# Optimization experiments

Measured on AMD Instinct MI355X. Metric: run time of the kernel, lower is better.

## Reference

```python
"""Hybrid bidirectional encoder trunk: two interleaved layers.

Layer i uses token mixer (i mod 2): 0 -> multi-head latent attention (MLA, low-rank
compressed q / kv with a decoupled shared rotary key), 1 -> grouped-query attention
(GQA) with per-head QK RMSNorm and 2-D axial rotary positions. In every layer the
active token mixer runs in parallel with a 4-head cross-attention head group into
256 memory tokens; both groups read ONE combined input projection and are merged by
concatenation into ONE output projection. Each layer then applies a dense SwiGLU FFN.
All attention is bidirectional (no masks).

Inputs:  x (BATCH, SEQ, D_MODEL) float32, mem (BATCH, 256, D_MODEL) float32, weights.
Output:  (BATCH, SEQ, D_MODEL)
"""
import jax, jax.numpy as jnp
from jax import lax

D_MODEL = 1024
BATCH = 8
SEQ = 8192
DEPTH = 2

GRID_W = 64
ROPE_THETA = 10000.0
Q_BLOCK = 128
EPS = 1e-6
N_MIXERS = 2

N_MEM = 256
MEM_HEADS = 4
MEM_HEAD_DIM = 128
MEM_W = MEM_HEADS * MEM_HEAD_DIM

MLA_HEADS = 8
MLA_Q_RANK = 384
MLA_KV_RANK = 256
MLA_NOPE = 128
MLA_ROPE = 64
MLA_V = 128
MLA_IN_W = MLA_Q_RANK + MLA_KV_RANK + MLA_ROPE

GQA_HEADS = 8
GQA_KV_HEADS = 2
GQA_HEAD_DIM = 128
GQA_Q_W = GQA_HEADS * GQA_HEAD_DIM
GQA_KV_W = GQA_KV_HEADS * GQA_HEAD_DIM
GQA_IN_W = GQA_Q_W + 2 * GQA_KV_W

MIX_W = MLA_HEADS * MLA_V + MEM_W

D_FF = -(-8 * D_MODEL // (3 * 256)) * 256


def _rmsnorm(x, g):
    x32 = x.astype(jnp.float32)
    y = x32 * lax.rsqrt(jnp.mean(x32 * x32, axis=-1, keepdims=True) + EPS)
    return (y * g.astype(jnp.float32)).astype(x.dtype)


def _axial_rope_tables(seq, dim, dtype):
    """cos/sin for 2-D axial rotary: first dim/2 dims -> row, last dim/2 -> column."""
    rows = seq // GRID_W
    row = jnp.repeat(jnp.arange(rows, dtype=jnp.float32), GRID_W)
    col = jnp.tile(jnp.arange(GRID_W, dtype=jnp.float32), rows)
    axis_dim = dim // 2
    inv = ROPE_THETA ** (-jnp.arange(0, axis_dim, 2, dtype=jnp.float32) / axis_dim)
    ang_r = row[:, None] * inv
    ang_c = col[:, None] * inv
    tabs = (jnp.cos(ang_r), jnp.sin(ang_r), jnp.cos(ang_c), jnp.sin(ang_c))
    return tuple(t[:, None, :].astype(dtype) for t in tabs)


def _rope_1d(x, cos, sin):
    x1, x2 = jnp.split(x, 2, axis=-1)
    return jnp.concatenate([x1 * cos - x2 * sin, x2 * cos + x1 * sin], axis=-1)


def _apply_axial_rope(x, tabs):
    cos_r, sin_r, cos_c, sin_c = tabs
    xr, xc = jnp.split(x, 2, axis=-1)
    return jnp.concatenate([_rope_1d(xr, cos_r, sin_r), _rope_1d(xc, cos_c, sin_c)], axis=-1)


def _blocked_attention(q_parts, k_parts, v, scale):
    """Bidirectional softmax attention swept over 128-query blocks.

    q_parts: list of (B,S,H,d_i); k_parts: list of (B,S,Hk,d_i) or (B,S,d_i) (shared over heads);
    v: (B,S,Hk,Dv); H = Hk * G, query head h uses kv head h // G. Returns (B,S,H,Dv).
    """
    B, S, Hk, Dv = v.shape
    H = q_parts[0].shape[2]
    G = H // Hk
    nb = S // Q_BLOCK
    qb = tuple(q.reshape(B, nb, Q_BLOCK, Hk, G, q.shape[-1]).transpose(1, 0, 2, 3, 4, 5)
               for q in q_parts)

    def one_block(qs):
        s = None
        for qp, kp in zip(qs, k_parts):
            eq = 'bqkgd,bskd->bkgqs' if kp.ndim == 4 else 'bqkgd,bsd->bkgqs'
            t = jnp.einsum(eq, qp, kp, preferred_element_type=jnp.float32)
            s = t if s is None else s + t
        p = jax.nn.softmax(s * scale, axis=-1).astype(v.dtype)
        return jnp.einsum('bkgqs,bskd->bqkgd', p, v)

    out = lax.map(one_block, qb)
    return out.transpose(1, 0, 2, 3, 4, 5).reshape(B, S, H, Dv)


def _mla_mixer(p, q_a_norm, w_q_b, kv_a_norm, w_kv_b, q_norm, k_norm, rope):
    B, S, _ = p.shape
    c_q = p[..., :MLA_Q_RANK]
    c_kv = p[..., MLA_Q_RANK:MLA_Q_RANK + MLA_KV_RANK]
    k_pe = p[..., MLA_Q_RANK + MLA_KV_RANK:]
    q = (_rmsnorm(c_q, q_a_norm) @ w_q_b).reshape(B, S, MLA_HEADS, MLA_NOPE + MLA_ROPE)
    kv = (_rmsnorm(c_kv, kv_a_norm) @ w_kv_b).reshape(B, S, MLA_HEADS, MLA_NOPE + MLA_V)
    q_nope = _rmsnorm(q[..., :MLA_NOPE], q_norm[:MLA_NOPE])
    q_pe = _apply_axial_rope(_rmsnorm(q[..., MLA_NOPE:], q_norm[MLA_NOPE:]), rope)
    k_nope = _rmsnorm(kv[..., :MLA_NOPE], k_norm[:MLA_NOPE])
    v = kv[..., MLA_NOPE:]
    k_pe = _apply_axial_rope(_rmsnorm(k_pe, k_norm[MLA_NOPE:])[:, :, None, :], rope)[:, :, 0, :]
    out = _blocked_attention([q_nope, q_pe], [k_nope, k_pe], v,
                             (MLA_NOPE + MLA_ROPE) ** -0.5)
    return out.reshape(B, S, MLA_HEADS * MLA_V)


def _gqa_mixer(p, q_norm, k_norm, rope):
    B, S, _ = p.shape
    q = p[..., :GQA_Q_W].reshape(B, S, GQA_HEADS, GQA_HEAD_DIM)
    k = p[..., GQA_Q_W:GQA_Q_W + GQA_KV_W].reshape(B, S, GQA_KV_HEADS, GQA_HEAD_DIM)
    v = p[..., GQA_Q_W + GQA_KV_W:].reshape(B, S, GQA_KV_HEADS, GQA_HEAD_DIM)
    q = _apply_axial_rope(_rmsnorm(q, q_norm), rope)
    k = _apply_axial_rope(_rmsnorm(k, k_norm), rope)
    out = _blocked_attention([q], [k], v, GQA_HEAD_DIM ** -0.5)
    return out.reshape(B, S, GQA_Q_W)


def _memory_attention(q, mem_n, w_kv, q_norm, k_norm):
    B, S, _ = q.shape
    M = mem_n.shape[1]
    q = _rmsnorm(q.reshape(B, S, MEM_HEADS, MEM_HEAD_DIM), q_norm)
    kv = (mem_n @ w_kv).reshape(B, M, 2, MEM_HEADS, MEM_HEAD_DIM)
    k = _rmsnorm(kv[:, :, 0], k_norm)
    v = kv[:, :, 1]
    s = jnp.einsum('bqhd,bmhd->bhqm', q, k, preferred_element_type=jnp.float32)
    p = jax.nn.softmax(s * (MEM_HEAD_DIM ** -0.5), axis=-1).astype(v.dtype)
    return jnp.einsum('bhqm,bmhd->bqhd', p, v).reshape(B, S, MEM_W)


def _swiglu(h, w_gate_up, w_down):
    gu = h @ w_gate_up
    g, u = gu[..., :D_FF], gu[..., D_FF:]
    return (jax.nn.silu(g) * u) @ w_down


def setup_inputs(seed: int = 0) -> dict:
    key = jax.random.key(seed)
    ks = iter(jax.random.split(key, 32))
    n_mla = (DEPTH + 1) // 2
    n_gqa = DEPTH // 2

    def w(shape, fan_in):
        return jax.random.normal(next(ks), shape, jnp.float32) * (fan_in ** -0.5)

    def gain(shape):
        return 1.0 + 0.05 * jax.random.normal(next(ks), shape, jnp.float32)

    return {
        "x": jax.random.normal(next(ks), (BATCH, SEQ, D_MODEL), jnp.float32),
        "mem": jax.random.normal(next(ks), (BATCH, N_MEM, D_MODEL), jnp.float32),
        "mem_norm": gain((D_MODEL,)),
        "norm_mix": gain((DEPTH, D_MODEL)),
        "norm_ffn": gain((DEPTH, D_MODEL)),
        "w_out": w((DEPTH, MIX_W, D_MODEL), MIX_W),
        "w_mem_kv": w((DEPTH, D_MODEL, 2 * MEM_W), D_MODEL),
        "memq_norm": gain((DEPTH, MEM_HEAD_DIM)),
        "memk_norm": gain((DEPTH, MEM_HEAD_DIM)),
        "w_gate_up": w((DEPTH, D_MODEL, 2 * D_FF), D_MODEL),
        "w_down": w((DEPTH, D_FF, D_MODEL), D_FF),
        "mla_w_in": w((n_mla, D_MODEL, MLA_IN_W + MEM_W), D_MODEL),
        "mla_q_a_norm": gain((n_mla, MLA_Q_RANK)),
        "mla_w_q_b": w((n_mla, MLA_Q_RANK, MLA_HEADS * (MLA_NOPE + MLA_ROPE)), MLA_Q_RANK),
        "mla_kv_a_norm": gain((n_mla, MLA_KV_RANK)),
        "mla_w_kv_b": w((n_mla, MLA_KV_RANK, MLA_HEADS * (MLA_NOPE + MLA_V)), MLA_KV_RANK),
        "mla_q_norm": gain((n_mla, MLA_NOPE + MLA_ROPE)),
        "mla_k_norm": gain((n_mla, MLA_NOPE + MLA_ROPE)),
        "gqa_w_in": w((n_gqa, D_MODEL, GQA_IN_W + MEM_W), D_MODEL),
        "gqa_q_norm": gain((n_gqa, GQA_HEAD_DIM)),
        "gqa_k_norm": gain((n_gqa, GQA_HEAD_DIM)),
    }


def reference(x, mem, mem_norm, norm_mix, norm_ffn, w_out, w_mem_kv, memq_norm, memk_norm,
              w_gate_up, w_down, mla_w_in, mla_q_a_norm, mla_w_q_b, mla_kv_a_norm, mla_w_kv_b,
              mla_q_norm, mla_k_norm, gqa_w_in, gqa_q_norm, gqa_k_norm):
    S = x.shape[1]
    rope_mla = _axial_rope_tables(S, MLA_ROPE, x.dtype)
    rope_gqa = _axial_rope_tables(S, GQA_HEAD_DIM, x.dtype)
    mem_n = _rmsnorm(mem, mem_norm)
    for i in range(DEPTH):
        j = i // N_MIXERS
        h = _rmsnorm(x, norm_mix[i])
        if i % N_MIXERS == 0:
            proj = h @ mla_w_in[j]
            mix = _mla_mixer(proj[..., :MLA_IN_W], mla_q_a_norm[j], mla_w_q_b[j],
                             mla_kv_a_norm[j], mla_w_kv_b[j], mla_q_norm[j], mla_k_norm[j],
                             rope_mla)
            q_mem = proj[..., MLA_IN_W:]
        else:
            proj = h @ gqa_w_in[j]
            mix = _gqa_mixer(proj[..., :GQA_IN_W], gqa_q_norm[j], gqa_k_norm[j], rope_gqa)
            q_mem = proj[..., GQA_IN_W:]
        mem_out = _memory_attention(q_mem, mem_n, w_mem_kv[i], memq_norm[i], memk_norm[i])
        x = x + jnp.concatenate([mix, mem_out], axis=-1) @ w_out[i]
        x = x + _swiglu(_rmsnorm(x, norm_ffn[i]), w_gate_up[i], w_down[i])
    return x
```

## Files before the change

kernel.hip:

```cpp
#include <hip/hip_runtime.h>
#include <hip/hip_cooperative_groups.h>
#include <cstdio>
#include <cstdint>
namespace cg = cooperative_groups;

#ifndef MK_ONE_LAUNCH
#define MK_ONE_LAUNCH 1
#endif

typedef unsigned short bf16_t;
typedef short bf16x8 __attribute__((ext_vector_type(8)));
typedef short s16x4 __attribute__((ext_vector_type(4)));
typedef float f32x4 __attribute__((ext_vector_type(4)));
typedef float f32x16 __attribute__((ext_vector_type(16)));
typedef unsigned u32x4 __attribute__((ext_vector_type(4)));
typedef unsigned u32x2 __attribute__((ext_vector_type(2)));
#define LAS __attribute__((address_space(3)))

constexpr int NTOK = 65536, SEQ = 8192, DM = 1024, DFF = 2816, NMEMROWS = 2048;
constexpr float EPS = 1e-6f;
constexpr float LOG2_THETA = 13.287712379549449f;
constexpr float INV2PI = 0.15915494309189535f;
constexpr size_t MiB = 1ull << 20;
constexpr size_t WS_WT_IN0 = 0;
constexpr size_t WS_WT_QB = WS_WT_IN0 + 1280ull * 1024 * 2;
constexpr size_t WS_WT_KVB = WS_WT_QB + 1536ull * 384 * 2;
constexpr size_t WS_WT_OUT = WS_WT_KVB + 2048ull * 256 * 2;
constexpr size_t WS_WT_MEMKV = WS_WT_OUT + 2ull * 1024 * 1536 * 2;
constexpr size_t WS_WT_GU = WS_WT_MEMKV + 2ull * 1024 * 1024 * 2;
constexpr size_t WS_WT_DN = WS_WT_GU + 2ull * 5632 * 1024 * 2;
constexpr size_t WS_WT_IN1 = WS_WT_DN + 2ull * 1024 * 2816 * 2;
constexpr size_t WS_WT_END = WS_WT_IN1 + 2048ull * 1024 * 2;
static_assert(WS_WT_END <= 56 * MiB, "weights region");
constexpr size_t WS_MEMN = 56 * MiB;
constexpr size_t WS_MEMKV = 60 * MiB;
constexpr size_t WS_BAR = 70 * MiB;
constexpr size_t WS_HM = 72 * MiB;
constexpr size_t WS_R = 264 * MiB;
constexpr size_t WS_Q = WS_R + 160 * MiB;
constexpr size_t WS_KV = WS_Q + 192 * MiB;
constexpr size_t WS_END = WS_KV + 256 * MiB;

struct Params { const float* in[21]; float* out; unsigned char* ws; int ph_lo, ph_hi; };

__device__ __forceinline__ float bf2f(bf16_t v) { return __uint_as_float(((unsigned)v) << 16); }
__device__ __forceinline__ bf16_t f2bf(float f) { unsigned u = __float_as_uint(f); u += 0x7FFFu + ((u >> 16) & 1u); return (bf16_t)(u >> 16); }
__device__ __forceinline__ unsigned cvtpk(float lo, float hi) { unsigned r; asm volatile("v_cvt_pk_bf16_f32 %0, %1, %2" : "=v"(r) : "v"(lo), "v"(hi)); return r; }
__device__ __forceinline__ float wave_sum(float v) {
#pragma unroll
  for (int o = 32; o > 0; o >>= 1) v += __shfl_xor(v, o, 64);
  return v;
}

__device__ __forceinline__ int opaque_tid() { int t = threadIdx.x; asm volatile("" : "+v"(t)); return t; }

namespace pg8 {
constexpr int BM = 256, BK = 64, HALF = 128, HTB = HALF * BK * 2, STAGE_BYTES = 8 * HTB, NXCD = 8, WGM = 8;
__device__ __forceinline__ int lds_byte(int r, int c) { const int st = (r >> 4) * 2 + (c >> 5), rr = r & 15, cc = c & 31, ob = rr * 64 + cc * 2; return st * 1024 + (ob ^ (((ob >> 9) & 1) << 5)); }
__device__ __forceinline__ void stage_rc(int b, int& R, int& C) { const int st = b / 1024, sb = b % 1024, swz = sb ^ (((sb >> 9) & 1) << 5); R = (st >> 1) * 16 + swz / 64; C = (st & 1) * 32 + (swz % 64) / 2; }
__device__ __forceinline__ int perm32(int rho) { const int n = rho >> 4, i = rho & 15; return 8 * (i >> 2) + 4 * n + (i & 3); }
struct Unit { int pm, pn; };
struct Gemm { const bf16_t* A; const bf16_t* Bt; int M, N, K, lda; };
struct StaticOrder {
  int nM, nN, nwg, G, c;
  __device__ void init(int M, int N, int G_, int c_) { nM = M / BM; nN = N / BM; nwg = nM * nN; G = G_; c = c_; }
  __device__ bool next(int i, Unit& u) const {
    const long L = (long)i * G + c; if (L >= nwg) return false;
    int wgid = (int)L; { const int q = nwg / NXCD, r = nwg % NXCD, xcd = wgid % NXCD, off = wgid / NXCD; wgid = (xcd < r ? xcd * (q + 1) : r * (q + 1) + (xcd - r) * q) + off; }
    const int nig = WGM * nN, gid = wgid / nig, fm = gid * WGM, gsz = (nM - fm) < WGM ? (nM - fm) : WGM;
    u.pm = fm + ((wgid % nig) % gsz); u.pn = (wgid % nig) / gsz; return true;
  }
};

struct EpiBf16 {
  static constexpr bool PERM = true;
  bf16_t* O; int ldc;
  __device__ __forceinline__ void operator()(const f32x4 (&acc)[2][2][4][2], const Unit& u, int wr, int wc, int fr, int fq) const {
    const int row0 = u.pm * BM + wr * 64 + fr, col0 = u.pn * BM + wc * 32 + 8 * fq;
#pragma unroll
    for (int ai = 0; ai < 2; ++ai)
#pragma unroll
      for (int m = 0; m < 4; ++m) { bf16_t* rowp = O + (size_t)(row0 + ai * HALF + m * 16) * ldc + col0;
#pragma unroll
        for (int bj = 0; bj < 2; ++bj) { const f32x4 v0 = acc[ai][bj][m][0], v1 = acc[ai][bj][m][1];
          u32x4 w; w.x = cvtpk(v0[0], v0[1]); w.y = cvtpk(v0[2], v0[3]); w.z = cvtpk(v1[0], v1[1]); w.w = cvtpk(v1[2], v1[3]);
          *(u32x4*)(rowp + bj * HALF) = w; } }
  }
};
struct EpiResF32 {
  static constexpr bool PERM = false;
  float* out; const float* res;
  __device__ __forceinline__ void operator()(const f32x4 (&acc)[2][2][4][2], const Unit& u, int wr, int wc, int fr, int fq) const {
    const int row0 = u.pm * BM + wr * 64 + fr, col0 = u.pn * BM + wc * 32 + 4 * fq;
#pragma unroll
    for (int ai = 0; ai < 2; ++ai)
#pragma unroll
      for (int m = 0; m < 4; ++m) { const size_t off = (size_t)(row0 + ai * HALF + m * 16) * DM + col0;
#pragma unroll
        for (int bj = 0; bj < 2; ++bj)
#pragma unroll
          for (int n = 0; n < 2; ++n) { const f32x4 r = *(const f32x4*)(res + off + bj * HALF + n * 16); *(f32x4*)(out + off + bj * HALF + n * 16) = r + acc[ai][bj][m][n]; } }
  }
};
struct EpiSwiGLU {
  static constexpr bool PERM = true;
  bf16_t* O;
  __device__ __forceinline__ void operator()(const f32x4 (&acc)[2][2][4][2], const Unit& u, int wr, int wc, int fr, int fq) const {
    const int row0 = u.pm * BM + wr * 64 + fr, col0 = u.pn * HALF + wc * 32 + 8 * fq;
#pragma unroll
    for (int ai = 0; ai < 2; ++ai)
#pragma unroll
      for (int m = 0; m < 4; ++m) { bf16_t* rowp = O + (size_t)(row0 + ai * HALF + m * 16) * DFF + col0;
        float y[8];
#pragma unroll
        for (int n = 0; n < 2; ++n)
#pragma unroll
          for (int j = 0; j < 4; ++j) { const float g = acc[ai][0][m][n][j], up = acc[ai][1][m][n][j];
            const float e = __builtin_amdgcn_exp2f(-g * 1.4426950408889634f);
            y[n * 4 + j] = g * __builtin_amdgcn_rcpf(1.0f + e) * up; }
        u32x4 w; w.x = cvtpk(y[0], y[1]); w.y = cvtpk(y[2], y[3]); w.z = cvtpk(y[4], y[5]); w.w = cvtpk(y[6], y[7]);
        *(u32x4*)rowp = w; }
  }
};

template <class Epi>
__device__ __forceinline__ void gemm_phase(LAS unsigned char* lds, const Gemm g, const StaticOrder& S, const Epi& E) {
  const int tid = opaque_tid(), wid = __builtin_amdgcn_readfirstlane(tid >> 6), lane = tid & 63, wr = wid >> 2, wc = wid & 3, fr = lane & 15, fq = lane >> 4;
  const int K = g.K, nt = K / BK, lda = g.lda;
  unsigned voffA[2], voffB[2];
#pragma unroll
  for (int i = 0; i < 2; ++i) { int R, C; stage_rc(tid * 16 + i * 8192, R, C); const int Rb = Epi::PERM ? ((R & ~31) + perm32(R & 31)) : R;
    voffA[i] = (unsigned)(R * lda + C) * 2u; voffB[i] = (unsigned)(Rb * K + C) * 2u; }
  const size_t kstep = (size_t)(BK * 2);
  const size_t hstepA = (size_t)HALF * lda * 2, hstepB = (size_t)HALF * K * 2;
  const size_t tstepA = 2 * hstepA, tstepB = 2 * hstepB;
  const unsigned ldsw = (unsigned)wid * 1024u;
  const int aoff = lds_byte(wr * 64 + fr, fq * 8), boff = lds_byte(wc * 32 + fr, fq * 8);
#define PG8_SA(b, h) (((b) * 2 + (h)) * HTB)
#define PG8_SB(b, h) ((4 + (b) * 2 + (h)) * HTB)
#define PG8_STAGE(bufoff, gbase, voff) do { _Pragma("unroll") for (int _i = 0; _i < 2; ++_i) \
    __builtin_amdgcn_global_load_lds((const unsigned*)((const char*)(gbase) + (voff)[_i]), (LAS unsigned*)(lds + (bufoff) + ldsw + _i * 8192), 16, 0, 0); } while (0)
#define PG8_LDA(dst, b, h) do { _Pragma("unroll") for (int m = 0; m < 4; ++m) _Pragma("unroll") for (int k = 0; k < 2; ++k) dst[m][k] = *(const LAS bf16x8*)(lds + PG8_SA(b, h) + aoff + m * 2048 + k * 1024); } while (0)
#define PG8_LDB(dst, b, h) do { _Pragma("unroll") for (int n = 0; n < 2; ++n) _Pragma("unroll") for (int k = 0; k < 2; ++k) dst[n][k] = *(const LAS bf16x8*)(lds + PG8_SB(b, h) + boff + n * 2048 + k * 1024); } while (0)
#define PG8_MMA(ai, bj, At, Bt) do { __builtin_amdgcn_s_setprio(1); _Pragma("unroll") for (int m = 0; m < 4; ++m) _Pragma("unroll") for (int n = 0; n < 2; ++n) _Pragma("unroll") for (int k = 0; k < 2; ++k) \
    acc[ai][bj][m][n] = __builtin_amdgcn_mfma_f32_16x16x32_bf16(Bt[n][k], At[m][k], acc[ai][bj][m][n], 0, 0, 0); __builtin_amdgcn_s_setprio(0); } while (0)
#define PG8_WAIT_V(n) asm volatile("s_waitcnt vmcnt(" #n ")" ::: "memory")
#define PG8_WAIT_L(n) asm volatile("s_waitcnt lgkmcnt(" #n ")" ::: "memory")
#define PG8_BAR __builtin_amdgcn_s_barrier()
#define PG8_SCHED __builtin_amdgcn_sched_barrier(0)
  Unit cur, nxt; int ui = 0;
  if (!S.next(0, cur)) return;
  f32x4 acc[2][2][4][2];
#pragma unroll
  for (int a = 0; a < 2; ++a)
#pragma unroll
    for (int b = 0; b < 2; ++b)
#pragma unroll
      for (int m = 0; m < 4; ++m)
#pragma unroll
        for (int n = 0; n < 2; ++n) acc[a][b][m][n] = (f32x4){0.f, 0.f, 0.f, 0.f};
  bf16x8 At[4][2], B0[2][2], B1[2][2];
  const char* cA = (const char*)g.A + (size_t)cur.pm * tstepA; const char* cB = (const char*)g.Bt + (size_t)cur.pn * tstepB;
  PG8_STAGE(PG8_SB(0, 0), cB, voffB); PG8_STAGE(PG8_SA(0, 0), cA, voffA); PG8_STAGE(PG8_SB(0, 1), cB + hstepB, voffB); PG8_STAGE(PG8_SA(0, 1), cA + hstepA, voffA);
  if (wr == 1) PG8_BAR;
  PG8_WAIT_V(4); PG8_BAR;
  PG8_STAGE(PG8_SB(1, 0), cB + kstep, voffB); PG8_STAGE(PG8_SA(1, 0), cA + kstep, voffA); PG8_STAGE(PG8_SB(1, 1), cB + hstepB + kstep, voffB);
  PG8_WAIT_V(6); PG8_BAR;
  for (;;) {
    const bool has_next = S.next(ui + 1, nxt);
    const char* nA = has_next ? (const char*)g.A + (size_t)nxt.pm * tstepA : cA; const char* nB = has_next ? (const char*)g.Bt + (size_t)nxt.pn * tstepB : cB;
    for (int t = 0; t < nt; t += 2) {
      const bool last = (t == nt - 2);
      const char* a1 = cA + (size_t)(t + 1) * kstep;
      const char* a2 = last ? nA : cA + (size_t)(t + 2) * kstep; const char* b2 = last ? nB : cB + (size_t)(t + 2) * kstep;
      const char* a3 = a2 + kstep; const char* b3 = b2 + kstep;
      PG8_LDB(B0, 0, 0); PG8_SCHED; PG8_LDA(At, 0, 0); PG8_STAGE(PG8_SA(1, 1), a1 + hstepA, voffA);
      PG8_WAIT_L(8); PG8_BAR; PG8_WAIT_L(0); PG8_MMA(0, 0, At, B0); PG8_BAR; PG8_SCHED;
      PG8_LDB(B1, 0, 1); PG8_STAGE(PG8_SB(0, 0), b2, voffB);
      PG8_BAR; PG8_WAIT_L(0); PG8_MMA(0, 1, At, B1); PG8_BAR;
      PG8_LDA(At, 0, 1); PG8_STAGE(PG8_SA(0, 0), a2, voffA);
      PG8_BAR; PG8_WAIT_L(0); PG8_MMA(1, 0, At, B0); PG8_BAR; PG8_SCHED;
      PG8_STAGE(PG8_SB(0, 1), b2 + hstepB, voffB);
      PG8_WAIT_V(6); PG8_BAR; PG8_MMA(1, 1, At, B1); PG8_BAR;
      PG8_LDB(B0, 1, 0); PG8_SCHED; PG8_LDA(At, 1, 0); PG8_STAGE(PG8_SA(0, 1), a2 + hstepA, voffA);
      PG8_WAIT_L(8); PG8_BAR; PG8_WAIT_L(0); PG8_MMA(0, 0, At, B0); PG8_BAR; PG8_SCHED;
      PG8_LDB(B1, 1, 1); PG8_STAGE(PG8_SB(1, 0), b3, voffB);
      PG8_BAR; PG8_WAIT_L(0); PG8_MMA(0, 1, At, B1); PG8_BAR;
      PG8_LDA(At, 1, 1); PG8_STAGE(PG8_SA(1, 0), a3, voffA);
      PG8_BAR; PG8_WAIT_L(0); PG8_MMA(1, 0, At, B0); PG8_BAR; PG8_SCHED;
      PG8_STAGE(PG8_SB(1, 1), b3 + hstepB, voffB);
      PG8_WAIT_V(6); PG8_BAR; PG8_MMA(1, 1, At, B1); PG8_BAR;
    }
    E(acc, cur, wr, wc, fr, fq);
    if (!has_next) break;
#pragma unroll
    for (int a = 0; a < 2; ++a)
#pragma unroll
      for (int b = 0; b < 2; ++b)
#pragma unroll
        for (int m = 0; m < 4; ++m)
// ... 317 lines not shown
#define XB_SPIN(cond, bar) do { unsigned _sp = 0; while (cond) { __builtin_amdgcn_s_sleep(1); \
    if ((++_sp & 255u) == 0u) { if (xb_ld(&(bar)[XB_TMO])) break; if (_sp > XB_SPIN_CAP) { atomicAdd(&(bar)[XB_TMO], 1u); break; } } } } while (0)
struct XcdBarrier { unsigned* bar; unsigned x; volatile LAS unsigned* st; };
__device__ __forceinline__ XcdBarrier xcd_barrier_post(unsigned* bar, volatile LAS unsigned* st) {
  XcdBarrier b; b.bar = bar; b.x = xb_xcc_id(); b.st = st;
  if (threadIdx.x == 0) (void)xb_add(&bar[XB_XCNT(b.x)], 1u);
  return b;
}
__device__ __forceinline__ void xcd_barrier_complete(unsigned* bar, unsigned x, unsigned& nloc, unsigned& nx) {
  const unsigned G = gridDim.x * gridDim.y * gridDim.z;
  unsigned sum, cnt, mine, sp = 0u;
  for (;;) {
    sum = 0u; cnt = 0u; mine = 0u;
#pragma unroll
    for (unsigned j = 0; j < 16; ++j) { const unsigned c = xb_ld(&bar[XB_XCNT(j)]); sum += c; cnt += (c > 0u) ? 1u : 0u; mine = (j == x) ? c : mine; }
    if (sum == G) break;
    __builtin_amdgcn_s_sleep(1);
    if ((++sp & 255u) == 0u) { if (xb_ld(&bar[XB_TMO])) break; if (sp > XB_SPIN_CAP) { atomicAdd(&bar[XB_TMO], 1u); break; } }
  }
  nloc = mine > 0u ? mine : 1u; nx = cnt > 0u ? cnt : 1u;
}
__device__ __forceinline__ void xcd_barrier(const XcdBarrier& b) {
  asm volatile("s_waitcnt vmcnt(0)" ::: "memory");
  __syncthreads();
  if (threadIdx.x == 0) {
    unsigned* bar = b.bar;
    __builtin_amdgcn_s_waitcnt(0);
    unsigned nloc = b.st[0], nx = b.st[1];
    if (nloc == 0u) { xcd_barrier_complete(bar, b.x, nloc, nx); b.st[0] = nloc; b.st[1] = nx; }
    const unsigned old = xb_add(&bar[XB_XSUB(b.x)], 1u);
    const unsigned gen = old / nloc;
    if (old + 1u == (gen + 1u) * nloc) {
      __builtin_amdgcn_fence(__ATOMIC_RELEASE, "agent");
      asm volatile("s_waitcnt vmcnt(0)" ::: "memory");
      const unsigned og = xb_add(&bar[XB_TOP], 1u);
      const unsigned tg = og / nx;
      if (og + 1u == (tg + 1u) * nx) xb_add(&bar[XB_TOPGEN], 1u);
      else XB_SPIN(xb_ld(&bar[XB_TOPGEN]) == tg, bar);
      __builtin_amdgcn_fence(__ATOMIC_ACQUIRE, "agent");
      xb_add(&bar[XB_XGEN(b.x)], 1u);
      asm volatile("s_waitcnt vmcnt(0)" ::: "memory");
    } else {
      XB_SPIN(xb_ld(&bar[XB_XGEN(b.x)]) == gen, bar);
      __builtin_amdgcn_fence(__ATOMIC_ACQUIRE, "agent");
      asm volatile("s_waitcnt vmcnt(0)" ::: "memory");
    }
  }
  __syncthreads();
}

constexpr int LDS_MAIN = pg8::STAGE_BYTES;
constexpr int LDS_BYTES = LDS_MAIN + 16;
static_assert(att::SHM_ATTN <= LDS_MAIN, "lds");
constexpr int NPHASE = 18;
#ifndef PHMASK
#define PHMASK 0xf
#endif
#ifndef REPMASK
#define REPMASK 0
#endif
#ifndef A128_SD
#define A128_SD 1
#endif
#ifndef KARG
#define KARG 0
#endif
#define wt_in0 ((bf16_t*)(p.ws + WS_WT_IN0))
#define wt_qb ((bf16_t*)(p.ws + WS_WT_QB))
#define wt_kvb ((bf16_t*)(p.ws + WS_WT_KVB))
#define wt_out ((bf16_t*)(p.ws + WS_WT_OUT))
#define wt_memkv ((bf16_t*)(p.ws + WS_WT_MEMKV))
#define wt_gu ((bf16_t*)(p.ws + WS_WT_GU))
#define wt_dn ((bf16_t*)(p.ws + WS_WT_DN))
#define wt_in1 ((bf16_t*)(p.ws + WS_WT_IN1))
#define memn ((bf16_t*)(p.ws + WS_MEMN))
#define memkv ((bf16_t*)(p.ws + WS_MEMKV))
#define hbuf ((bf16_t*)(p.ws + WS_HM))
#define mix ((bf16_t*)(p.ws + WS_HM))
#define proj ((bf16_t*)(p.ws + WS_R))
#define act ((bf16_t*)(p.ws + WS_R))
#define qbuf ((bf16_t*)(p.ws + WS_Q))
#define kvbuf ((bf16_t*)(p.ws + WS_KV))

struct GemmJob { const bf16_t* A; int lda; const bf16_t* Bt; int M, N, K; int kind; bf16_t* O; int ldc; const float* res; int coff; };

__device__ __forceinline__ int gemm_jobs(const Params& p, int ph, int gi, GemmJob& j) {
  const float* x = p.in[0];
  j.M = NTOK; j.res = nullptr; j.coff = 0; j.O = nullptr; j.ldc = 0;
  switch (ph) {
  case 1:
    if (gi == 0) { j.A = hbuf; j.lda = 1024; j.Bt = wt_in0; j.N = 1280; j.K = 1024; j.kind = 0; j.O = proj; j.ldc = 1280; }
    else { j.A = memn; j.lda = 1024; j.Bt = wt_memkv + (size_t)(gi - 1) * 1024 * 1024; j.M = NMEMROWS; j.N = 1024; j.K = 1024; j.kind = 0; j.O = memkv + (size_t)(gi - 1) * NMEMROWS * 1024; j.ldc = 1024; j.coff = (gi - 1) * 128; }
    return 3;
  case 3:
    if (gi == 0) { j.A = proj; j.lda = 1280; j.Bt = wt_qb; j.N = 1536; j.K = 384; j.kind = 0; j.O = qbuf; j.ldc = 1536; }
    else { j.A = proj + 384; j.lda = 1280; j.Bt = wt_kvb; j.N = 2048; j.K = 256; j.kind = 0; j.O = kvbuf; j.ldc = 2048; }
    return 2;
  case 6: case 14: { const int L = ph == 6 ? 0 : 1;
    j.A = mix; j.lda = 1536; j.Bt = wt_out + (size_t)L * 1024 * 1536; j.N = 1024; j.K = 1536; j.kind = 1; j.res = L == 0 ? x : p.out; return 1; }
  case 8: case 16: { const int L = ph == 8 ? 0 : 1;
    j.A = hbuf; j.lda = 1024; j.Bt = wt_gu + (size_t)L * 5632 * 1024; j.N = 5632; j.K = 1024; j.kind = 2; j.O = act; return 1; }
  case 9: case 17: { const int L = ph == 9 ? 0 : 1;
    j.A = act; j.lda = DFF; j.Bt = wt_dn + (size_t)L * 1024 * 2816; j.N = 1024; j.K = DFF; j.kind = 1; j.res = p.out; return 1; }
  case 11:
    j.A = hbuf; j.lda = 1024; j.Bt = wt_in1; j.N = 2048; j.K = 1024; j.kind = 0; j.O = proj; j.ldc = 2048; return 1;
  default: return 0;
  }
}

__global__ __launch_bounds__(512) void mega(Params p_) {
  extern __shared__ __attribute__((aligned(16))) unsigned char shm[];
  LAS unsigned char* glds = (LAS unsigned char*)shm;
  char* alds = (char*)shm;
  const Params* pp = (const Params*)__builtin_amdgcn_kernarg_segment_ptr();
  const int ph_lo = p_.ph_lo, ph_hi = p_.ph_hi;
  volatile LAS unsigned* bst = (volatile LAS unsigned*)(glds + LDS_MAIN);
  if (threadIdx.x == 0) { bst[0] = 0u; bst[1] = 0u; }
  __syncthreads();
  const XcdBarrier xb = xcd_barrier_post((unsigned*)(p_.ws + WS_BAR), bst);
  if (ph_lo < 0) cg::this_grid().sync();

  for (int ph = ph_lo; ph < ph_hi; ++ph) {
    if (ph == 2) continue;
#if KARG
    asm volatile("" : "+s"(pp));
    const Params& p = *pp;
#else
    const Params& p = p_;
#endif
    const float* x = p.in[0];
    for (int rep = 0; rep < 1 + ((REPMASK >> ph) & 1); ++rep) {
    const int tid_ = opaque_tid(), wid = tid_ >> 6, lane = tid_ & 63;
    const int gw = blockIdx.x * 8 + wid, nw = gridDim.x * 8;
    if (PHMASK & 1) switch (ph) {
    case 0: {
      prep_w<2>(p.in[11], 1024, 1216, wt_in0, 1280, nullptr);
      prep_w<3>(p.in[13], 384, 1536, wt_qb, 1536, p.in[12]);
      prep_w<0>(p.in[15], 256, 2048, wt_kvb, 2048, p.in[14]);
      for (int i = 0; i < 2; ++i) {
        prep_w<0>(p.in[5] + (size_t)i * 1536 * 1024, 1536, 1024, wt_out + (size_t)i * 1024 * 1536, 1024, nullptr);
        prep_w<0>(p.in[6] + (size_t)i * 1024 * 1024, 1024, 1024, wt_memkv + (size_t)i * 1024 * 1024, 1024, nullptr);
        prep_w<1>(p.in[9] + (size_t)i * 1024 * 5632, 1024, 5632, wt_gu + (size_t)i * 5632 * 1024, 5632, nullptr);
        prep_w<0>(p.in[10] + (size_t)i * 2816 * 1024, 2816, 1024, wt_dn + (size_t)i * 1024 * 2816, 1024, nullptr);
      }
      prep_w<0>(p.in[18], 1024, 2048, wt_in1, 2048, nullptr);
      rms_rows(p.in[1], p.in[2], memn, NMEMROWS);
      rms_rows(x, p.in[3], hbuf, NTOK);
    } break;
    case 4: {
      const int l16 = lane & 15, l8 = lane & 7;
      float inv64[8], g_mq[8], g_qn[8], g_qp[8], g_kn[8], g_kp[8];
#pragma unroll
      for (int j = 0; j < 8; ++j) inv64[j] = exp2f(-(float)(2 * ((l8 & 1) * 8 + j)) * (1.f / 32.f) * LOG2_THETA);
      load8(g_mq, p.in[7] + l16 * 8); load8(g_qn, p.in[16] + l16 * 8); load8(g_qp, p.in[16] + 128 + l8 * 8); load8(g_kn, p.in[17] + l16 * 8); load8(g_kp, p.in[17] + 128 + l8 * 8);
      const bool first64 = !(l8 & 2);
      for (int t = gw; t < NTOK; t += nw) {
        const int sq = t & (SEQ - 1); const float pos64 = (float)((l8 < 4) ? (sq >> 6) : (sq & 63));
        bf16_t* pr = proj + (size_t)t * 1280 + lane * 8; bf16_t* qrow = qbuf + (size_t)t * 1536 + lane * 8; bf16_t* kvrow = kvbuf + (size_t)t * 2048 + lane * 8;
        const u32x4 P0 = *(const u32x4*)pr, P1 = *(const u32x4*)(pr + 512);
        u32x4 P2 = {0u, 0u, 0u, 0u}; if (lane < 32) P2 = *(const u32x4*)(pr + 1024);
        const u32x4 Q0 = *(const u32x4*)qrow, Q1 = *(const u32x4*)(qrow + 512), Q2 = *(const u32x4*)(qrow + 1024);
        const u32x4 KV0 = *(const u32x4*)kvrow, KV1 = *(const u32x4*)(kvrow + 512), KV2 = *(const u32x4*)(kvrow + 1024), KV3 = *(const u32x4*)(kvrow + 1536);
        float a[8], b[8];
        unpack8(P0, a); unpack8(P1, b);
        const float s0 = sumsq8(a), s1 = sumsq8(b);
        const float ssq = wave_sum(lane < 48 ? s0 : 0.f), sskv = wave_sum((lane >= 48 ? s0 : 0.f) + (lane < 16 ? s1 : 0.f));
        const float rs_q = rsqrtf(ssq * (1.f / 384.f) + EPS), rs_kv = rsqrtf(sskv * (1.f / 256.f) + EPS);
        norm8<16>(b, g_mq); if (lane >= 16) *(u32x4*)(pr + 512) = pack8(b);
        unpack8(P2, a);
        { const float s8 = group_sum<8>(sumsq8(a)), s16 = s8 + __shfl_xor(s8, 8, 64);
          const float rsA = rsqrtf(s16 * (1.f / 128.f) + EPS), rsB = rsqrtf(s8 * (1.f / 64.f) + EPS);
#pragma unroll
          for (int j = 0; j < 8; ++j) { b[j] = a[j] * rsB * g_kp[j]; a[j] = a[j] * rsA * g_mq[j]; }
          rope8<2>(b, inv64, pos64, first64);
#pragma unroll
          for (int j = 0; j < 8; ++j) a[j] = lane < 16 ? a[j] : b[j];
          if (lane < 24) *(u32x4*)(pr + 1024) = pack8(a); }
        unpack8(Q0, a);
#pragma unroll
        for (int j = 0; j < 8; ++j) a[j] *= rs_q;
        norm8<16>(a, g_qn); *(u32x4*)qrow = pack8(a);
        unpack8(Q1, a);
#pragma unroll
        for (int j = 0; j < 8; ++j) a[j] *= rs_q;
        norm8<16>(a, g_qn); *(u32x4*)(qrow + 512) = pack8(a);
        unpack8(Q2, a);
#pragma unroll
        for (int j = 0; j < 8; ++j) a[j] *= rs_q;
        norm8<8>(a, g_qp); rope8<2>(a, inv64, pos64, first64); *(u32x4*)(qrow + 1024) = pack8(a);
        const bool is_k = !((lane >> 4) & 1);
#define KVCHUNK(W, OFF) do { unpack8(W, a); _Pragma("unroll") for (int j = 0; j < 8; ++j) { a[j] *= rs_kv; b[j] = a[j]; } norm8<16>(b, g_kn); \
          _Pragma("unroll") for (int j = 0; j < 8; ++j) a[j] = is_k ? b[j] : a[j]; *(u32x4*)(kvrow + (OFF)) = pack8(a); } while (0)
        KVCHUNK(KV0, 0); KVCHUNK(KV1, 512); KVCHUNK(KV2, 1024); KVCHUNK(KV3, 1536);
#undef KVCHUNK
      }
      for (int r = gw; r < 2 * NMEMROWS; r += nw) {
        float g_mk[8]; load8(g_mk, p.in[8] + (r / NMEMROWS) * 128 + l16 * 8);
        bf16_t* row = memkv + (size_t)r * 1024 + lane * 8;
        float a[8]; unpack8(*(const u32x4*)row, a); norm8<16>(a, g_mk); *(u32x4*)row = pack8(a);
      }
    } break;
    case 7: case 15: rms_rows(p.out, p.in[4] + (ph == 7 ? 0 : 1024), hbuf, NTOK); break;
    case 10: rms_rows(p.out, p.in[3] + 1024, hbuf, NTOK); break;
    case 12: {
      const int l16 = lane & 15;
      float inv128[8], g_q[8], g_k[8], g_mq[8];
#pragma unroll
      for (int j = 0; j < 8; ++j) inv128[j] = exp2f(-(float)(2 * ((l16 & 3) * 8 + j)) * (1.f / 64.f) * LOG2_THETA);
      load8(g_q, p.in[19] + l16 * 8); load8(g_k, p.in[20] + l16 * 8); load8(g_mq, p.in[7] + 128 + l16 * 8);
      const bool first128 = !(l16 & 4);
      for (int t = gw; t < NTOK; t += nw) {
        const int sq = t & (SEQ - 1); const float pos128 = (float)((l16 < 8) ? (sq >> 6) : (sq & 63));
        bf16_t* row = proj + (size_t)t * 2048 + lane * 8;
        const u32x4 W0 = *(const u32x4*)row, W1 = *(const u32x4*)(row + 512), W2 = *(const u32x4*)(row + 1024), W3 = *(const u32x4*)(row + 1536);
        float a[8];
        unpack8(W0, a); norm8<16>(a, g_q); rope8<4>(a, inv128, pos128, first128); *(u32x4*)row = pack8(a);
        unpack8(W1, a); norm8<16>(a, g_q); rope8<4>(a, inv128, pos128, first128); *(u32x4*)(row + 512) = pack8(a);
        unpack8(W2, a); norm8<16>(a, g_k); rope8<4>(a, inv128, pos128, first128); if (lane < 32) *(u32x4*)(row + 1024) = pack8(a);
        unpack8(W3, a); norm8<16>(a, g_mq); *(u32x4*)(row + 1536) = pack8(a);
      }
    } break;
    default: break;
    }
    if (PHMASK & 2) {
      GemmJob j; const int ng = gemm_jobs(p, ph, 0, j);
      for (int gi = 0; gi < ng; ++gi) {
        if (gi) gemm_jobs(p, ph, gi, j);
        if (j.kind == 0) pg8::run_gemm(glds, j.A, j.lda, j.Bt, j.M, j.N, j.K, pg8::EpiBf16{j.O, j.ldc}, j.coff);
        else if (j.kind == 1) pg8::run_gemm(glds, j.A, j.lda, j.Bt, j.M, j.N, j.K, pg8::EpiResF32{p.out, j.res}, j.coff);
        else pg8::run_gemm(glds, j.A, j.lda, j.Bt, j.M, j.N, j.K, pg8::EpiSwiGLU{j.O}, j.coff);
      }
    }
    if ((PHMASK & 12) && (ph == 5 || ph == 13)) {
      const int L = ph == 5 ? 0 : 1;
      att::AttnJob a;
      if (L == 0) {
        a.Q = qbuf; a.Q2 = qbuf + 1024; a.ldq = 1536; a.qhs = 128; a.K = kvbuf; a.ldk = 2048; a.khs = 256; a.kbs = (long)SEQ * 2048; a.K2 = proj + 1152; a.ldk2 = 1280;
        a.V = kvbuf + 128; a.ldv = 2048; a.O = mix; a.H = 8; a.gshift = 0; a.seq = SEQ; a.nunits = 2048; a.scale = 0.072168783648703220f;
        if (PHMASK & 4) att::run_attn<192, 1>(a, alds);
      } else {
        a.Q = proj; a.Q2 = proj; a.ldq = 2048; a.qhs = 128; a.K = proj + 1024; a.ldk = 2048; a.khs = 128; a.kbs = (long)SEQ * 2048; a.K2 = proj; a.ldk2 = 0;
        a.V = proj + 1280; a.ldv = 2048; a.O = mix; a.H = 8; a.gshift = 2; a.seq = SEQ; a.nunits = 2048; a.scale = 0.088388347648318440f;
      }
      for (int pass = (L == 0 ? 1 : 0); pass < 2; ++pass) {
        if (pass == 1) {
          a.Q = L == 0 ? proj + 640 : proj + 1536; a.Q2 = a.Q; a.ldq = L == 0 ? 1280 : 2048; a.qhs = 128;
          a.K = memkv + (size_t)L * NMEMROWS * 1024; a.ldk = 1024; a.khs = 128; a.kbs = 256 * 1024; a.K2 = a.K; a.ldk2 = 0;
          a.V = a.K + 512; a.ldv = 1024; a.O = mix + 1024; a.H = 4; a.gshift = 0; a.seq = 256; a.nunits = 1024; a.scale = 0.088388347648318440f;
        }
        if (PHMASK & 8) att::run_attn<128, A128_SD>(a, alds);
      }
    }
    }
    if (ph + 1 < ph_hi) xcd_barrier(xb);
  }
}

extern "C" void kernel_launch(void* const* d_in, const int* in_sizes, int n_in, void* d_out, int out_size, void* d_ws, size_t ws_size, hipStream_t stream) {
  static int grid = 0;
  if (grid == 0) {
    if (n_in != 21 || in_sizes[0] != NTOK * DM || out_size != NTOK * DM || ws_size < WS_END) {
      fprintf(stderr, "kernel_launch: shape/workspace mismatch (n_in %d, in0 %d, out %d, ws %zu, need %zu)\n", n_in, n_in > 0 ? in_sizes[0] : -1, out_size, ws_size, (size_t)WS_END);
      grid = -1; return; }
    int dev = 0, cus = 0, per_cu = 0;
    (void)hipGetDevice(&dev); (void)hipDeviceGetAttribute(&cus, hipDeviceAttributeMultiprocessorCount, dev);
    if (hipFuncSetAttribute((const void*)mega, hipFuncAttributeMaxDynamicSharedMemorySize, LDS_BYTES) != hipSuccess) { fprintf(stderr, "kernel_launch: hipFuncSetAttribute failed\n"); grid = -1; return; }
    if (hipOccupancyMaxActiveBlocksPerMultiprocessor(&per_cu, (const void*)mega, 512, LDS_BYTES) != hipSuccess || per_cu < 1) { fprintf(stderr, "kernel_launch: occupancy query says %d\n", per_cu); per_cu = 1; }
    (void)hipGetLastError();
    grid = cus * 1;
    if (grid <= 0) grid = 256;
  }
  if (grid < 0) return;
  if (hipMemsetAsync((char*)d_ws + WS_BAR, 0, XCD_BAR_WORDS * 4, stream) != hipSuccess) { fprintf(stderr, "kernel_launch: memset of barrier words failed\n"); return; }
  Params p{};
  for (int i = 0; i < 21; ++i) p.in[i] = (const float*)d_in[i];
  p.out = (float*)d_out; p.ws = (unsigned char*)d_ws;
#if MK_ONE_LAUNCH
  p.ph_lo = 0; p.ph_hi = NPHASE;
  void* args[] = {&p};
  hipError_t e = hipLaunchCooperativeKernel((const void*)mega, dim3(grid), dim3(512), args, LDS_BYTES, stream);
  if (e != hipSuccess) fprintf(stderr, "kernel_launch: cooperative launch failed: %s (grid %d)\n", hipGetErrorString(e), grid);
#else
  for (int ph = 0; ph < NPHASE; ++ph) {
    p.ph_lo = ph; p.ph_hi = ph + 1;
    hipLaunchKernelGGL(mega, dim3(grid), dim3(512), LDS_BYTES, stream, p);
  }
#endif
}
```

Before: 10.10 ms.

## Fuse RMSNorm into GEMM epilogues via per-row sum-of-squares and folded gains

The residual-add epilogue now also writes a bf16 copy of the updated activations and atomically accumulates each row's sum of squares. The following GEMMs consume that unnormalized bf16 copy and apply the rsqrt row scale in their own epilogue, with the norm gains folded into the prepared weights. This removes the standalone rms_rows phases (7, 10, 15), each a full read and write pass over the activations. In exchange it adds atomic traffic, an extra bf16 write in the residual epilogue, and a zero-init of the row-sum buffers. Separately, the in-place norm/rope phases gain a 'dry' mode for rep==0 that writes to scratch buffers instead of overwriting their inputs.

```diff
diff --git a/kernel.hip b/kernel.hip
--- a/kernel.hip
+++ b/kernel.hip
@@ -35,10 +35,12 @@
 constexpr size_t WS_MEMN = 56 * MiB;
 constexpr size_t WS_MEMKV = 60 * MiB;
 constexpr size_t WS_BAR = 70 * MiB;
+constexpr size_t WS_ROWSS = 70 * MiB + 65536;
 constexpr size_t WS_HM = 72 * MiB;
 constexpr size_t WS_R = 264 * MiB;
 constexpr size_t WS_Q = WS_R + 160 * MiB;
 constexpr size_t WS_KV = WS_Q + 192 * MiB;
+constexpr size_t WS_XB = WS_R + 352 * MiB;
 constexpr size_t WS_END = WS_KV + 256 * MiB;
 
 struct Params { const float* in[21]; float* out; unsigned char* ws; int ph_lo, ph_hi; };
@@ -74,48 +76,66 @@
 
 struct EpiBf16 {
   static constexpr bool PERM = true;
-  bf16_t* O; int ldc;
+  bf16_t* O; int ldc; const float* rowss;
   __device__ __forceinline__ void operator()(const f32x4 (&acc)[2][2][4][2], const Unit& u, int wr, int wc, int fr, int fq) const {
     const int row0 = u.pm * BM + wr * 64 + fr, col0 = u.pn * BM + wc * 32 + 8 * fq;
 #pragma unroll
     for (int ai = 0; ai < 2; ++ai)
 #pragma unroll
-      for (int m = 0; m < 4; ++m) { bf16_t* rowp = O + (size_t)(row0 + ai * HALF + m * 16) * ldc + col0;
-#pragma unroll
-        for (int bj = 0; bj < 2; ++bj) { const f32x4 v0 = acc[ai][bj][m][0], v1 = acc[ai][bj][m][1];
+      for (int m = 0; m < 4; ++m) { const int row = row0 + ai * HALF + m * 16; bf16_t* rowp = O + (size_t)row * ldc + col0;
+        const float rs = rowss ? rsqrtf(rowss[row] * (1.f / DM) + EPS) : 1.f;
+#pragma unroll
+        for (int bj = 0; bj < 2; ++bj) { const f32x4 v0 = acc[ai][bj][m][0] * rs, v1 = acc[ai][bj][m][1] * rs;
           u32x4 w; w.x = cvtpk(v0[0], v0[1]); w.y = cvtpk(v0[2], v0[3]); w.z = cvtpk(v1[0], v1[1]); w.w = cvtpk(v1[2], v1[3]);
           *(u32x4*)(rowp + bj * HALF) = w; } }
   }
 };
 struct EpiResF32 {
   static constexpr bool PERM = false;
-  float* out; const float* res;
+  float* out; const float* res; bf16_t* xb; float* rowss;
   __device__ __forceinline__ void operator()(const f32x4 (&acc)[2][2][4][2], const Unit& u, int wr, int wc, int fr, int fq) const {
     const int row0 = u.pm * BM + wr * 64 + fr, col0 = u.pn * BM + wc * 32 + 4 * fq;
 #pragma unroll
     for (int ai = 0; ai < 2; ++ai)
 #pragma unroll
-      for (int m = 0; m < 4; ++m) { const size_t off = (size_t)(row0 + ai * HALF + m * 16) * DM + col0;
-#pragma unroll
-        for (int bj = 0; bj < 2; ++bj)
-#pragma unroll
-          for (int n = 0; n < 2; ++n) { const f32x4 r = *(const f32x4*)(res + off + bj * HALF + n * 16); *(f32x4*)(out + off + bj * HALF + n * 16) = r + acc[ai][bj][m][n]; } }
+      for (int mp = 0; mp < 4; mp += 2) {
+        f32x4 r[2][2][2];
+#pragma unroll
+        for (int mm = 0; mm < 2; ++mm) { const size_t off = (size_t)(row0 + ai * HALF + (mp + mm) * 16) * DM + col0;
+#pragma unroll
+          for (int bj = 0; bj < 2; ++bj)
+#pragma unroll
+            for (int n = 0; n < 2; ++n) r[mm][bj][n] = *(const f32x4*)(res + off + bj * HALF + n * 16); }
+#pragma unroll
+        for (int mm = 0; mm < 2; ++mm) { const int row = row0 + ai * HALF + (mp + mm) * 16; const size_t off = (size_t)row * DM + col0;
+          float ss = 0.f;
+#pragma unroll
+          for (int bj = 0; bj < 2; ++bj)
+#pragma unroll
+            for (int n = 0; n < 2; ++n) { const f32x4 v = r[mm][bj][n] + acc[ai][bj][mp + mm][n];
+              *(f32x4*)(out + off + bj * HALF + n * 16) = v;
+              if (xb) { u32x2 w; w.x = cvtpk(v[0], v[1]); w.y = cvtpk(v[2], v[3]); *(u32x2*)(xb + off + bj * HALF + n * 16) = w;
+                ss += v[0] * v[0] + v[1] * v[1] + v[2] * v[2] + v[3] * v[3]; } }
+          if (xb) { ss += __shfl_xor(ss, 16, 64); ss += __shfl_xor(ss, 32, 64); if (fq == 0) unsafeAtomicAdd(rowss + row, ss); }
+        }
+      }
   }
 };
 struct EpiSwiGLU {
   static constexpr bool PERM = true;
-  bf16_t* O;
+  bf16_t* O; const float* rowss;
   __device__ __forceinline__ void operator()(const f32x4 (&acc)[2][2][4][2], const Unit& u, int wr, int wc, int fr, int fq) const {
     const int row0 = u.pm * BM + wr * 64 + fr, col0 = u.pn * HALF + wc * 32 + 8 * fq;
 #pragma unroll
     for (int ai = 0; ai < 2; ++ai)
 #pragma unroll
-      for (int m = 0; m < 4; ++m) { bf16_t* rowp = O + (size_t)(row0 + ai * HALF + m * 16) * DFF + col0;
+      for (int m = 0; m < 4; ++m) { const int row = row0 + ai * HALF + m * 16; bf16_t* rowp = O + (size_t)row * DFF + col0;
+        const float rs = rsqrtf(rowss[row] * (1.f / DM) + EPS);
         float y[8];
 #pragma unroll
         for (int n = 0; n < 2; ++n)
 #pragma unroll
-          for (int j = 0; j < 4; ++j) { const float g = acc[ai][0][m][n][j], up = acc[ai][1][m][n][j];
+          for (int j = 0; j < 4; ++j) { const float g = acc[ai][0][m][n][j] * rs, up = acc[ai][1][m][n][j] * rs;
             const float e = __builtin_amdgcn_exp2f(-g * 1.4426950408889634f);
             y[n * 4 + j] = g * __builtin_amdgcn_rcpf(1.0f + e) * up; }
         u32x4 w; w.x = cvtpk(y[0], y[1]); w.y = cvtpk(y[2], y[3]); w.z = cvtpk(y[4], y[5]); w.w = cvtpk(y[6], y[7]);
@@ -599,11 +619,12 @@
 #define qbuf ((bf16_t*)(p.ws + WS_Q))
 #define kvbuf ((bf16_t*)(p.ws + WS_KV))
 
-struct GemmJob { const bf16_t* A; int lda; const bf16_t* Bt; int M, N, K; int kind; bf16_t* O; int ldc; const float* res; int coff; };
+struct GemmJob { const bf16_t* A; int lda; const bf16_t* Bt; int M, N, K; int kind; bf16_t* O; int ldc; const float* res; int coff; const float* rs_in; float* rs_out; };
 
 __device__ __forceinline__ int gemm_jobs(const Params& p, int ph, int gi, GemmJob& j) {
   const float* x = p.in[0];
-  j.M = NTOK; j.res = nullptr; j.coff = 0; j.O = nullptr; j.ldc = 0;
+  j.M = NTOK; j.res = nullptr; j.coff = 0; j.O = nullptr; j.ldc = 0; j.rs_in = nullptr; j.rs_out = nullptr;
+  float* rowss = (float*)(p.ws + WS_ROWSS); bf16_t* xbuf = (bf16_t*)(p.ws + WS_XB);
   switch (ph) {
   case 1:
     if (gi == 0) { j.A = hbuf; j.lda = 1024; j.Bt = wt_in0; j.N = 1280; j.K = 1024; j.kind = 0; j.O = proj; j.ldc = 1280; }
@@ -614,13 +635,13 @@
     else { j.A = proj + 384; j.lda = 1280; j.Bt = wt_kvb; j.N = 2048; j.K = 256; j.kind = 0; j.O = kvbuf; j.ldc = 2048; }
     return 2;
   case 6: case 14: { const int L = ph == 6 ? 0 : 1;
-    j.A = mix; j.lda = 1536; j.Bt = wt_out + (size_t)L * 1024 * 1536; j.N = 1024; j.K = 1536; j.kind = 1; j.res = L == 0 ? x : p.out; return 1; }
+    j.A = mix; j.lda = 1536; j.Bt = wt_out + (size_t)L * 1024 * 1536; j.N = 1024; j.K = 1536; j.kind = 1; j.res = L == 0 ? x : p.out; j.rs_out = rowss + (size_t)(L == 0 ? 0 : 2) * NTOK; j.O = xbuf; return 1; }
   case 8: case 16: { const int L = ph == 8 ? 0 : 1;
-    j.A = hbuf; j.lda = 1024; j.Bt = wt_gu + (size_t)L * 5632 * 1024; j.N = 5632; j.K = 1024; j.kind = 2; j.O = act; return 1; }
+    j.A = xbuf; j.lda = 1024; j.Bt = wt_gu + (size_t)L * 5632 * 1024; j.N = 5632; j.K = 1024; j.kind = 2; j.O = act; j.rs_in = rowss + (size_t)(L == 0 ? 0 : 2) * NTOK; return 1; }
   case 9: case 17: { const int L = ph == 9 ? 0 : 1;
-    j.A = act; j.lda = DFF; j.Bt = wt_dn + (size_t)L * 1024 * 2816; j.N = 1024; j.K = DFF; j.kind = 1; j.res = p.out; return 1; }
+    j.A = act; j.lda = DFF; j.Bt = wt_dn + (size_t)L * 1024 * 2816; j.N = 1024; j.K = DFF; j.kind = 1; j.res = p.out; if (L == 0) { j.rs_out = rowss + (size_t)NTOK; j.O = xbuf; } return 1; }
   case 11:
-    j.A = hbuf; j.lda = 1024; j.Bt = wt_in1; j.N = 2048; j.K = 1024; j.kind = 0; j.O = proj; j.ldc = 2048; return 1;
+    j.A = xbuf; j.lda = 1024; j.Bt = wt_in1; j.N = 2048; j.K = 1024; j.kind = 0; j.O = proj; j.ldc = 2048; j.rs_in = rowss + (size_t)NTOK; return 1;
   default: return 0;
   }
 }
@@ -638,7 +659,7 @@
   if (ph_lo < 0) cg::this_grid().sync();
 
   for (int ph = ph_lo; ph < ph_hi; ++ph) {
-    if (ph == 2) continue;
+    if (ph == 2 || ph == 7 || ph == 10 || ph == 15) continue;
 #if KARG
     asm volatile("" : "+s"(pp));
     const Params& p = *pp;
@@ -657,10 +678,11 @@
       for (int i = 0; i < 2; ++i) {
         prep_w<0>(p.in[5] + (size_t)i * 1536 * 1024, 1536, 1024, wt_out + (size_t)i * 1024 * 1536, 1024, nullptr);
         prep_w<0>(p.in[6] + (size_t)i * 1024 * 1024, 1024, 1024, wt_memkv + (size_t)i * 1024 * 1024, 1024, nullptr);
-        prep_w<1>(p.in[9] + (size_t)i * 1024 * 5632, 1024, 5632, wt_gu + (size_t)i * 5632 * 1024, 5632, nullptr);
+        prep_w<1>(p.in[9] + (size_t)i * 1024 * 5632, 1024, 5632, wt_gu + (size_t)i * 5632 * 1024, 5632, p.in[4] + i * 1024);
         prep_w<0>(p.in[10] + (size_t)i * 2816 * 1024, 2816, 1024, wt_dn + (size_t)i * 1024 * 2816, 1024, nullptr);
       }
-      prep_w<0>(p.in[18], 1024, 2048, wt_in1, 2048, nullptr);
+      prep_w<0>(p.in[18], 1024, 2048, wt_in1, 2048, p.in[3] + 1024);
+      for (int i = blockIdx.x * 512 + tid_; i < 3 * NTOK; i += gridDim.x * 512) ((float*)(p.ws + WS_ROWSS))[i] = 0.f;
       rms_rows(p.in[1], p.in[2], memn, NMEMROWS);
       rms_rows(x, p.in[3], hbuf, NTOK);
     } break;
@@ -674,6 +696,7 @@
       for (int t = gw; t < NTOK; t += nw) {
         const int sq = t & (SEQ - 1); const float pos64 = (float)((l8 < 4) ? (sq >> 6) : (sq & 63));
         bf16_t* pr = proj + (size_t)t * 1280 + lane * 8; bf16_t* qrow = qbuf + (size_t)t * 1536 + lane * 8; bf16_t* kvrow = kvbuf + (size_t)t * 2048 + lane * 8;
+        const bool dry = REPMASK && rep == 0; bf16_t* qdst = dry ? (bf16_t*)(p.ws + WS_HM) + (size_t)t * 1536 + lane * 8 : qrow; bf16_t* kvdst = dry ? (bf16_t*)p.out + (size_t)t * 2048 + lane * 8 : kvrow;
         const u32x4 P0 = *(const u32x4*)pr, P1 = *(const u32x4*)(pr + 512);
         u32x4 P2 = {0u, 0u, 0u, 0u}; if (lane < 32) P2 = *(const u32x4*)(pr + 1024);
         const u32x4 Q0 = *(const u32x4*)qrow, Q1 = *(const u32x4*)(qrow + 512), Q2 = *(const u32x4*)(qrow + 1024);
@@ -683,7 +706,7 @@
         const float s0 = sumsq8(a), s1 = sumsq8(b);
         const float ssq = wave_sum(lane < 48 ? s0 : 0.f), sskv = wave_sum((lane >= 48 ? s0 : 0.f) + (lane < 16 ? s1 : 0.f));
         const float rs_q = rsqrtf(ssq * (1.f / 384.f) + EPS), rs_kv = rsqrtf(sskv * (1.f / 256.f) + EPS);
-        norm8<16>(b, g_mq); if (lane >= 16) *(u32x4*)(pr + 512) = pack8(b);
+        norm8<16>(b, g_mq); if (lane >= 16 && !dry) *(u32x4*)(pr + 512) = pack8(b);
         unpack8(P2, a);
         { const float s8 = group_sum<8>(sumsq8(a)), s16 = s8 + __shfl_xor(s8, 8, 64);
           const float rsA = rsqrtf(s16 * (1.f / 128.f) + EPS), rsB = rsqrtf(s8 * (1.f / 64.f) + EPS);
@@ -692,26 +715,26 @@
           rope8<2>(b, inv64, pos64, first64);
 #pragma unroll
           for (int j = 0; j < 8; ++j) a[j] = lane < 16 ? a[j] : b[j];
-          if (lane < 24) *(u32x4*)(pr + 1024) = pack8(a); }
+          if (lane < 24 && !dry) *(u32x4*)(pr + 1024) = pack8(a); }
         unpack8(Q0, a);
 #pragma unroll
         for (int j = 0; j < 8; ++j) a[j] *= rs_q;
-        norm8<16>(a, g_qn); *(u32x4*)qrow = pack8(a);
+        norm8<16>(a, g_qn); *(u32x4*)qdst = pack8(a);
         unpack8(Q1, a);
 #pragma unroll
         for (int j = 0; j < 8; ++j) a[j] *= rs_q;
-        norm8<16>(a, g_qn); *(u32x4*)(qrow + 512) = pack8(a);
+        norm8<16>(a, g_qn); *(u32x4*)(qdst + 512) = pack8(a);
         unpack8(Q2, a);
 #pragma unroll
         for (int j = 0; j < 8; ++j) a[j] *= rs_q;
-        norm8<8>(a, g_qp); rope8<2>(a, inv64, pos64, first64); *(u32x4*)(qrow + 1024) = pack8(a);
+        norm8<8>(a, g_qp); rope8<2>(a, inv64, pos64, first64); *(u32x4*)(qdst + 1024) = pack8(a);
         const bool is_k = !((lane >> 4) & 1);
 #define KVCHUNK(W, OFF) do { unpack8(W, a); _Pragma("unroll") for (int j = 0; j < 8; ++j) { a[j] *= rs_kv; b[j] = a[j]; } norm8<16>(b, g_kn); \
-          _Pragma("unroll") for (int j = 0; j < 8; ++j) a[j] = is_k ? b[j] : a[j]; *(u32x4*)(kvrow + (OFF)) = pack8(a); } while (0)
+          _Pragma("unroll") for (int j = 0; j < 8; ++j) a[j] = is_k ? b[j] : a[j]; *(u32x4*)(kvdst + (OFF)) = pack8(a); } while (0)
         KVCHUNK(KV0, 0); KVCHUNK(KV1, 512); KVCHUNK(KV2, 1024); KVCHUNK(KV3, 1536);
 #undef KVCHUNK
       }
-      for (int r = gw; r < 2 * NMEMROWS; r += nw) {
+      if (!(REPMASK && rep == 0)) for (int r = gw; r < 2 * NMEMROWS; r += nw) {
         float g_mk[8]; load8(g_mk, p.in[8] + (r / NMEMROWS) * 128 + l16 * 8);
         bf16_t* row = memkv + (size_t)r * 1024 + lane * 8;
         float a[8]; unpack8(*(const u32x4*)row, a); norm8<16>(a, g_mk); *(u32x4*)row = pack8(a);
@@ -729,12 +752,13 @@
       for (int t = gw; t < NTOK; t += nw) {
         const int sq = t & (SEQ - 1); const float pos128 = (float)((l16 < 8) ? (sq >> 6) : (sq & 63));
         bf16_t* row = proj + (size_t)t * 2048 + lane * 8;
+        bf16_t* dst = (REPMASK && rep == 0) ? row + 128ull * MiB : row;
         const u32x4 W0 = *(const u32x4*)row, W1 = *(const u32x4*)(row + 512), W2 = *(const u32x4*)(row + 1024), W3 = *(const u32x4*)(row + 1536);
         float a[8];
-        unpack8(W0, a); norm8<16>(a, g_q); rope8<4>(a, inv128, pos128, first128); *(u32x4*)row = pack8(a);
-        unpack8(W1, a); norm8<16>(a, g_q); rope8<4>(a, inv128, pos128, first128); *(u32x4*)(row + 512) = pack8(a);
-        unpack8(W2, a); norm8<16>(a, g_k); rope8<4>(a, inv128, pos128, first128); if (lane < 32) *(u32x4*)(row + 1024) = pack8(a);
-        unpack8(W3, a); norm8<16>(a, g_mq); *(u32x4*)(row + 1536) = pack8(a);
+        unpack8(W0, a); norm8<16>(a, g_q); rope8<4>(a, inv128, pos128, first128); *(u32x4*)dst = pack8(a);
+        unpack8(W1, a); norm8<16>(a, g_q); rope8<4>(a, inv128, pos128, first128); *(u32x4*)(dst + 512) = pack8(a);
+        unpack8(W2, a); norm8<16>(a, g_k); rope8<4>(a, inv128, pos128, first128); if (lane < 32) *(u32x4*)(dst + 1024) = pack8(a);
+        unpack8(W3, a); norm8<16>(a, g_mq); *(u32x4*)(dst + 1536) = pack8(a);
       }
     } break;
     default: break;
@@ -743,9 +767,9 @@
       GemmJob j; const int ng = gemm_jobs(p, ph, 0, j);
       for (int gi = 0; gi < ng; ++gi) {
         if (gi) gemm_jobs(p, ph, gi, j);
-        if (j.kind == 0) pg8::run_gemm(glds, j.A, j.lda, j.Bt, j.M, j.N, j.K, pg8::EpiBf16{j.O, j.ldc}, j.coff);
-        else if (j.kind == 1) pg8::run_gemm(glds, j.A, j.lda, j.Bt, j.M, j.N, j.K, pg8::EpiResF32{p.out, j.res}, j.coff);
-        else pg8::run_gemm(glds, j.A, j.lda, j.Bt, j.M, j.N, j.K, pg8::EpiSwiGLU{j.O}, j.coff);
+        if (j.kind == 0) pg8::run_gemm(glds, j.A, j.lda, j.Bt, j.M, j.N, j.K, pg8::EpiBf16{j.O, j.ldc, j.rs_in}, j.coff);
+        else if (j.kind == 1) pg8::run_gemm(glds, j.A, j.lda, j.Bt, j.M, j.N, j.K, pg8::EpiResF32{p.out, j.res, j.rs_out ? j.O : nullptr, j.rs_out}, j.coff);
+        else pg8::run_gemm(glds, j.A, j.lda, j.Bt, j.M, j.N, j.K, pg8::EpiSwiGLU{j.O, j.rs_in}, j.coff);
       }
     }
     if ((PHMASK & 12) && (ph == 5 || ph == 13)) {
```

Measured after the change: 10.04 ms. About the same (-0.6%).
